# Kernel tuning notes

Measured on AMD Instinct MI355X. Metric: run time of the kernel, lower is better.

The kernel has to match this reference:

```python
import functools
import jax, jax.numpy as jnp
from jax import lax
import numpy as np

D_MODEL = 1024
BATCH = 32
SEQ = 256
DEPTH = 2
DEC_BATCH = 2
DEC_SEQ = 1024
PAST_LEN = 256

GRID_W = 64
DH = 64
H_A = 8
KV_A = 2
H_B = 8
H_C = 8
H_D = 8
KV_D = 2
D_MIX_EVEN = (H_A + H_B) * DH
D_MIX_ODD = (H_C + H_D) * DH
D_FF = 2816
ADA_CHUNKS = 9
QBLOCK = 128
MLSTM_CHUNK = 64
NA_KH = 8
NA_KW = 16
NA_SLAB = 2 * NA_KW
SWA_WIN = 128
ROPE_THETA = 10000.0
ROPE_FREQS = DH // 4
ATTN_SCALE = DH ** -0.5
NEG_INF = -1e30
EPS = 1e-6
EVEN_SIZES = (H_A * DH, KV_A * DH, KV_A * DH, H_B * DH, H_B * DH, H_B * DH, 4 * H_B, H_B * DH)
ODD_SIZES = (H_C * DH, H_C * DH, H_C * DH, H_D * DH, KV_D * DH, KV_D * DH)


def rms_norm(x, g):
    xf = x.astype(jnp.float32)
    y = xf * lax.rsqrt(jnp.mean(xf * xf, axis=-1, keepdims=True) + EPS)
    return (y * g.astype(jnp.float32)).astype(x.dtype)


def modulate(h, shift, scale):
    return h * (1 + scale) + shift


def adaln(cond, w, b):
    m = jax.nn.silu(cond) @ w + b
    m = m.reshape(-1, 1, ADA_CHUNKS, D_MODEL)
    return [m[:, :, i] for i in range(ADA_CHUNKS)]


def swiglu(h, w_in, w_out):
    g, u = jnp.split(h @ w_in, 2, axis=-1)
    return (jax.nn.silu(g) * u) @ w_out


def split_cols(p, sizes):
    return jnp.split(p, np.cumsum(sizes)[:-1].tolist(), axis=-1)


def axial_rope(L, dtype):
    t = jnp.arange(L)
    pos = jnp.stack([t // GRID_W, t % GRID_W], axis=-1).astype(jnp.float32)
    freqs = ROPE_THETA ** (-jnp.arange(ROPE_FREQS, dtype=jnp.float32) / ROPE_FREQS)
    ang = (pos[:, :, None] * freqs).reshape(L, 2 * ROPE_FREQS)
    return jnp.cos(ang)[:, None, :].astype(dtype), jnp.sin(ang)[:, None, :].astype(dtype)


def apply_rope(x, cos, sin):
    x1, x2 = jnp.split(x, 2, axis=-1)
    return jnp.concatenate([x1 * cos - x2 * sin, x2 * cos + x1 * sin], axis=-1)


def attend_dense(q, k, v, sink=None):
    B, L, H, dh = q.shape
    KV = k.shape[2]
    G = H // KV
    nb = L // QBLOCK
    qb = q.reshape(B, nb, QBLOCK, KV, G, dh).swapaxes(0, 1)

    def block(qblk):
        s = jnp.einsum('bqkgd,bskd->bkgqs', qblk, k).astype(jnp.float32) * ATTN_SCALE
        if sink is None:
            p = jax.nn.softmax(s, axis=-1)
        else:
            sk = jnp.broadcast_to(sink.astype(jnp.float32).reshape(KV, G, 1, 1), s.shape[:-1] + (1,))
            p = jax.nn.softmax(jnp.concatenate([sk, s], axis=-1), axis=-1)[..., 1:]
        return jnp.einsum('bkgqs,bskd->bqkgd', p.astype(v.dtype), v)

    o = lax.map(block, qb)
    return o.swapaxes(0, 1).reshape(B, L, H * dh)


def swa_latent(q, k, v, k_ctx, v_ctx, sink):
    B, L, H, dh = q.shape
    KV = k.shape[2]
    G = H // KV
    nb = L // QBLOCK
    span = QBLOCK + 2 * SWA_WIN
    pad = ((0, 0), (SWA_WIN, SWA_WIN), (0, 0), (0, 0))
    kidx = jnp.arange(nb)[:, None] * QBLOCK + jnp.arange(span)[None, :]
    kb = jnp.pad(k, pad)[:, kidx]
    vb = jnp.pad(v, pad)[:, kidx]
    qb = q.reshape(B, nb, QBLOCK, KV, G, dh)
    s_loc = jnp.einsum('bnqkgd,bnskd->bnkgqs', qb, kb).astype(jnp.float32) * ATTN_SCALE
    qpos = jnp.arange(L).reshape(nb, QBLOCK)
    kpos = kidx - SWA_WIN
    ok = ((kpos[:, None, :] >= 0) & (kpos[:, None, :] < L)
          & (jnp.abs(kpos[:, None, :] - qpos[:, :, None]) <= SWA_WIN))
    s_loc = jnp.where(ok[None, :, None, None], s_loc, NEG_INF)
    s_ctx = jnp.einsum('bnqkgd,bskd->bnkgqs', qb, k_ctx).astype(jnp.float32) * ATTN_SCALE
    sk = jnp.broadcast_to(sink.astype(jnp.float32).reshape(1, 1, KV, G, 1, 1), s_ctx.shape[:-1] + (1,))
    p = jax.nn.softmax(jnp.concatenate([sk, s_ctx, s_loc], axis=-1), axis=-1).astype(v.dtype)
    P = k_ctx.shape[1]
    o = (jnp.einsum('bnkgqs,bskd->bnqkgd', p[..., 1:1 + P], v_ctx)
         + jnp.einsum('bnkgqs,bnskd->bnqkgd', p[..., 1 + P:], vb))
    return o.reshape(B, L, H * dh)


def na_latent(q, k, v, k_ctx, v_ctx, rpb):
    B, L, H, dh = q.shape
    rows = L // GRID_W
    kh = min(NA_KH, rows)
    ncb = GRID_W // NA_KW
    r = jnp.arange(rows)
    row_idx = jnp.clip(r - kh // 2, 0, rows - kh)[:, None] + jnp.arange(kh)[None, :]
    qcol = jnp.arange(GRID_W).reshape(ncb, NA_KW)
    col_idx = (jnp.clip(jnp.arange(ncb) * NA_KW - NA_KW // 2, 0, GRID_W - NA_SLAB)[:, None]
               + jnp.arange(NA_SLAB)[None, :])
    win_start = jnp.clip(qcol - NA_KW // 2, 0, GRID_W - NA_KW)
    col_ok = ((col_idx[:, None, :] >= win_start[..., None])
              & (col_idx[:, None, :] < win_start[..., None] + NA_KW))
    mask = jnp.broadcast_to(col_ok[:, :, None, :], (ncb, NA_KW, kh, NA_SLAB)).reshape(ncb, NA_KW, kh * NA_SLAB)
    gi = row_idx[:, None, :, None]
    gj = col_idx[None, :, None, :]
    kg = k.reshape(B, rows, GRID_W, H, dh)[:, gi, gj].reshape(B, rows, ncb, kh * NA_SLAB, H, dh)
    vg = v.reshape(B, rows, GRID_W, H, dh)[:, gi, gj].reshape(B, rows, ncb, kh * NA_SLAB, H, dh)
    qg = q.reshape(B, rows, ncb, NA_KW, H, dh)
    s_win = jnp.einsum('brnqhd,brnshd->brnhqs', qg, kg).astype(jnp.float32) * ATTN_SCALE
    dy = row_idx - r[:, None] + (NA_KH - 1)
    dx = jnp.clip(col_idx[:, None, :] - qcol[..., None] + (NA_KW - 1), 0, 2 * NA_KW - 2)
    bias = rpb.astype(jnp.float32)[:, dy[:, None, None, :, None], dx[None, :, :, None, :]]
    bias = bias.transpose(1, 2, 0, 3, 4, 5).reshape(rows, ncb, H, NA_KW, kh * NA_SLAB)
    s_win = jnp.where(mask[None, None, :, None], s_win + bias[None], NEG_INF)
    s_ctx = jnp.einsum('brnqhd,bshd->brnhqs', qg, k_ctx).astype(jnp.float32) * ATTN_SCALE
    p = jax.nn.softmax(jnp.concatenate([s_ctx, s_win], axis=-1), axis=-1).astype(v.dtype)
    P = k_ctx.shape[1]
    o = (jnp.einsum('brnhqs,bshd->brnqhd', p[..., :P], v_ctx)
         + jnp.einsum('brnhqs,brnshd->brnqhd', p[..., P:], vg))
    return o.reshape(B, L, H * dh)


def mlstm_scan(q, k, v, i_pre, f_pre, C0, n0, m0):
    B, L, H, dh = q.shape
    nc = L // MLSTM_CHUNK
    f32 = jnp.float32

    def chunks(a):
        return a.astype(f32).reshape((B, nc, MLSTM_CHUNK) + a.shape[2:]).swapaxes(0, 1)

    xs = (chunks(q), chunks(k) * (dh ** -0.5), chunks(v), chunks(i_pre),
          chunks(jax.nn.log_sigmoid(f_pre.astype(f32))))
    tri = jnp.tril(jnp.ones((MLSTM_CHUNK, MLSTM_CHUNK), dtype=bool))

    def step(carry, xc):
        C, n, m = carry
        qc, kc, vc, li, lf = xc
        li = li.swapaxes(1, 2)
        b = jnp.cumsum(lf.swapaxes(1, 2), axis=-1)
        d = jnp.where(tri, b[..., :, None] - b[..., None, :] + li[..., None, :], -jnp.inf)
        inter = b + m[..., None]
        mt = jnp.maximum(inter, d.max(axis=-1))
        w = jnp.exp(d - mt[..., None]) * jnp.einsum('bthd,bshd->bhts', qc, kc)
        w_inter = jnp.exp(inter - mt)
        num = (jnp.einsum('bhts,bshd->bhtd', w, vc)
               + w_inter[..., None] * jnp.einsum('bthk,bhkv->bhtv', qc, C))
        den = w.sum(axis=-1) + w_inter * jnp.einsum('bthk,bhk->bht', qc, n)
        h = num / jnp.maximum(jnp.abs(den), jnp.exp(-mt))[..., None]
        b_last = b[..., -1]
        dec = b_last[..., None] - b + li
        m_new = jnp.maximum(b_last + m, dec.max(axis=-1))
        ws = jnp.exp(dec - m_new[..., None])
        wc = jnp.exp(b_last + m - m_new)
        C_new = wc[..., None, None] * C + jnp.einsum('bhs,bshk,bshv->bhkv', ws, kc, vc)
        n_new = wc[..., None] * n + jnp.einsum('bhs,bshk->bhk', ws, kc)
        return (C_new, n_new, m_new), h.swapaxes(1, 2)

    (C, n, m), hs = lax.scan(step, (C0.astype(f32), n0.astype(f32), m0.astype(f32)), xs)
    return hs.swapaxes(0, 1).reshape(B, L, H, dh), C, n, m


def mlstm_bidir(qb, kb, vb, gates, ob, head_g, C0, n0, m0):
    B, L = qb.shape[:2]
    flip = lambda a: a[:, ::-1]
    hf, Cf, nf, mf = mlstm_scan(qb, kb, vb, gates[:, :, 0], gates[:, :, 1], C0[:, 0], n0[:, 0], m0[:, 0])
    hb, Cb, nb_, mb = mlstm_scan(flip(qb), flip(kb), flip(vb), flip(gates[:, :, 2]), flip(gates[:, :, 3]),
                                 C0[:, 1], n0[:, 1], m0[:, 1])
    h = (hf + flip(hb)).astype(qb.dtype)
    y = jax.nn.sigmoid(ob) * rms_norm(h, head_g.reshape(H_B, DH)).reshape(B, L, H_B * DH)
    return y, jnp.stack([Cf, Cb], axis=1), jnp.stack([nf, nb_], axis=1), jnp.stack([mf, mb], axis=1)


def even_project(h, w_in, qk_g, gate_b):
    B, L, _ = h.shape
    qa, ka, va, qb, kb, vb, gates, ob = split_cols(h @ w_in, EVEN_SIZES)
    qa = rms_norm(qa.reshape(B, L, H_A, DH), qk_g[0])
    ka = rms_norm(ka.reshape(B, L, KV_A, DH), qk_g[1])
    va = va.reshape(B, L, KV_A, DH)
    heads = lambda a: a.reshape(B, L, H_B, DH)
    gates = (gates + gate_b).reshape(B, L, 4, H_B)
    return qa, ka, va, heads(qb), heads(kb), heads(vb), gates, ob


def even_mixer_context(h, params):
    w_in, w_out, qk_g, gate_b, head_g = params
    B = h.shape[0]
    qa, ka, va, qb, kb, vb, gates, ob = even_project(h, w_in, qk_g, gate_b)
    ya = attend_dense(qa, ka, va)
    C0 = jnp.zeros((B, 2, H_B, DH, DH), jnp.float32)
    n0 = jnp.zeros((B, 2, H_B, DH), jnp.float32)
    m0 = jnp.zeros((B, 2, H_B), jnp.float32)
    yb, C, n, m = mlstm_bidir(qb, kb, vb, gates, ob, head_g, C0, n0, m0)
    return jnp.concatenate([ya, yb], axis=-1) @ w_out, (ka, va, C, n, m)


def even_mixer_latent(h, params, cache):
    w_in, w_out, qk_g, gate_b, head_g = params
    k_ctx, v_ctx, C0, n0, m0 = cache
    L = h.shape[1]
    qa, ka, va, qb, kb, vb, gates, ob = even_project(h, w_in, qk_g, gate_b)
    cos, sin = axial_rope(L, qa.dtype)
    qa, ka = apply_rope(qa, cos, sin), apply_rope(ka, cos, sin)
    ya = attend_dense(qa, jnp.concatenate([k_ctx.astype(ka.dtype), ka], axis=1),
                      jnp.concatenate([v_ctx.astype(va.dtype), va], axis=1))
    yb = mlstm_bidir(qb, kb, vb, gates, ob, head_g, C0, n0, m0)[0]
    return jnp.concatenate([ya, yb], axis=-1) @ w_out, ()

# ... rest of the reference not shown
```

## Files before the change

kernel.hip:

```cpp
#include <hip/hip_runtime.h>
#include <hip/hip_cooperative_groups.h>
#include <cstdio>
namespace cg = cooperative_groups;

#ifndef REP_MASK
#define REP_MASK 0
#endif
#ifndef SINGLE_LAUNCH
#define SINGLE_LAUNCH 1
#endif

typedef unsigned short u16;
typedef __attribute__((ext_vector_type(8))) short bf16x8;
typedef __attribute__((ext_vector_type(4))) float f32x4;
typedef __attribute__((ext_vector_type(4))) unsigned u32x4;
#define LAS __attribute__((address_space(3)))

constexpr int D = 1024, NCTX = 8192, MTOK = 10240;
constexpr int DFF = 2816, NFF = 5632;
constexpr int P0N = 2848, P0P = 3072, P1N = 2304;
constexpr int PSTR = 2944;
constexpr float EPS = 1e-6f;

enum { I_XP = 0, I_XS, I_C0K, I_C0V, I_SC, I_SN, I_SM, I_NAK, I_NAV, I_SWK, I_SWV, I_C, I_CCTX, I_NF,
// ... 89 lines not shown
#pragma unroll
    for (int ps = 0; ps < 4; ++ps) {
      int k = r + ps * 16;
      float4 v = make_float4(0.f, 0.f, 0.f, 0.f);
      if (ok) v = *(const float4*)(W + (size_t)(kt * 64 + k) * N + src);
      float* tt = T + k * 65 + c;
      tt[0] = v.x; tt[1] = v.y; tt[2] = v.z; tt[3] = v.w;
    }
  }
  if (biasp && t < 192) T[4224 + t] = shp[(t >> 6) * 9216 + kt * 64 + (t & 63)];
  __syncthreads();
  if (valid && biasp && t < 192) {
    int a = t >> 6, c = t & 63;
    int src;
    if (perm == 1) src = ((nt & 3) < 2 ? 0 : DFF) + (nt >> 2) * 128 + (nt & 1) * 64 + c;
    else { int bj = (nt & 3) >> 1, wc = (nt & 1) * 2 + (c >> 5), w = c & 31; src = (nt >> 2) * 256 + wc * 64 + bj * 32 + w; }
    if (src < N) {
      const float* sh = T + 4224 + a * 64;
      float acc = 0.f;
#pragma unroll 16
      for (int k = 0; k < 64; ++k) acc += sh[k] * T[k * 65 + c];
      unsafeAtomicAdd(biasp + a * NFF + src, acc);
    }
  }
  if (valid) {
    int n = t >> 2, kp = t & 3;
    unsigned o[8];
#pragma unroll
    for (int i = 0; i < 8; ++i) {
      float a = T[(kp * 16 + 2 * i) * 65 + n], b = T[(kp * 16 + 2 * i + 1) * 65 + n];
      o[i] = pack2(a, b);
    }
    uint4* dst = (uint4*)(Wt + (size_t)(nt * 64 + n) * K + kt * 64 + kp * 16);
    dst[0] = make_uint4(o[0], o[1], o[2], o[3]);
    dst[1] = make_uint4(o[4], o[5], o[6], o[7]);
  }
  __syncthreads();
}

__device__ void adaln_unit(CP p, int u, float* sm, int t, bool valid) {
  int l = u / 144, cg_ = u % 144;
  if (!valid) { l = 0; cg_ = 0; }
  const float* W = p->in[(l ? I_L1 : I_L0) + L_ADAW];
  const float* B = p->in[(l ? I_L1 : I_L0) + L_ADAB];
  float* sc = sm;
  float* red = sm + 3072;
  for (int i = t; i < 3072; i += 256) {
    int cnd = i >> 10, k = i & 1023;
    float v = (cnd == 0) ? p->in[I_CCTX][k] : p->in[I_C][(cnd - 1) * 1024 + k];
    sc[i] = v / (1.f + expf(-v));
  }
  __syncthreads();
  int kp = t >> 4, c4 = t & 15;
  float acc[3][4];
#pragma unroll
  for (int a = 0; a < 3; ++a)
#pragma unroll
    for (int e = 0; e < 4; ++e) acc[a][e] = 0.f;
  for (int kk = 0; kk < 64; ++kk) {
    int k = kp * 64 + kk;
    float4 w = *(const float4*)(W + (size_t)k * 9216 + cg_ * 64 + c4 * 4);
#pragma unroll
    for (int a = 0; a < 3; ++a) {
      float s = sc[a * 1024 + k];
      acc[a][0] += s * w.x; acc[a][1] += s * w.y; acc[a][2] += s * w.z; acc[a][3] += s * w.w;
    }
  }
#pragma unroll
  for (int a = 0; a < 3; ++a)
#pragma unroll
    for (int e = 0; e < 4; ++e) red[(kp * 3 + a) * 64 + c4 * 4 + e] = acc[a][e];
  __syncthreads();
  if (valid && t < 192) {
    int a = t >> 6, col = t & 63;
    float s = 0.f;
    for (int q = 0; q < 16; ++q) s += red[(q * 3 + a) * 64 + col];
    s += B[cg_ * 64 + col];
    float* mod = (float*)(p->ws + OFF_MOD);
    mod[(l * 3 + a) * 9216 + cg_ * 64 + col] = s;
  }
  __syncthreads();
}

__device__ __forceinline__ void prep_a_phase(CP p, float* sm) {
  const int tid = get_tid(), half = tid >> 8, t = tid & 255;
  float* smh = sm + half * 8192;
  constexpr int U_CONV = 3328, U_ADA = 288, U_ROPE = 64;
  for (int ub = blockIdx.x * 2; ub < U_ADA; ub += gridDim.x * 2) {
    int u = ub + half;
    adaln_unit(p, u, smh, t, u < U_ADA);
  }
  for (int ub = blockIdx.x * 2; ub < U_CONV; ub += gridDim.x * 2) {
    int u = ub + half;
    bool valid = u < U_CONV;
    if (!valid) u = 0;
    const float* W; u16* Wt; int K, tt;
    if (u < 2816) {
      int mi = u / 704; tt = u % 704;
      int l = mi >> 1, f = mi & 1;
      W = p->in[(l ? I_L1 : I_L0) + (f ? L_F2O : L_F1O)];
      Wt = (u16*)(p->ws + OFF_WOUT + mi * SZ_WOUT);
      K = DFF;
    } else {
      int v = u - 2816; int l = v / 256; tt = v % 256;
      W = p->in[(l ? I_L1 : I_L0) + L_MO]; Wt = (u16*)(p->ws + OFF_WMO + (size_t)l * D * D * 2); K = 1024;
    }
    int nt = tt % 16, kt = tt / 16;
    conv_tile(W, K, 1024, Wt, 0, kt, nt, smh, t, valid, nullptr, nullptr);
  }
  for (int u = blockIdx.x; u < U_ROPE; u += gridDim.x) {
    int e = u * 512 + tid;
    int tk = e >> 5, i = e & 31;
    float pos = (i < 16) ? (float)(tk >> 6) : (float)(tk & 63);
    float fr = powf(10000.f, -(float)(i & 15) / 16.f);
    float ang = pos * fr;
    float* rc = (float*)(p->ws + OFF_ROPE);
    rc[e] = cosf(ang);
    rc[32768 + e] = sinf(ang);
  }
}

__device__ __forceinline__ void prep_b_phase(CP p, float* sm, const int dry) {
  const int tid = get_tid(), half = tid >> 8, t = tid & 255, lane = tid & 63, w = tid >> 6;
  float* smh = sm + half * 8192;
  const float* mod = (const float*)(p->ws + OFF_MOD);
  float* bias = (float*)(p->ws + OFF_BIAS);
  constexpr int U_CONV = 6976;
  for (int ub = blockIdx.x * 2; ub < U_CONV; ub += gridDim.x * 2) {
    int u = ub + half;
    bool valid = u < U_CONV;
    if (!valid) u = 0;
    const float* W; u16* Wt; int N, perm, tt, ntn, l, which;
    if (u < 5632) {
      int mi = u / 1408; tt = u % 1408;
      l = mi >> 1; int f = mi & 1; which = f ? 2 : 0;
      W = p->in[(l ? I_L1 : I_L0) + (f ? L_F2I : L_F1I)];
      Wt = (u16*)(p->ws + OFF_WIN + mi * SZ_WIN);
      N = NFF; perm = 1; ntn = 88;
    } else if (u < 6400) {
      tt = u - 5632; l = 0; which = 1; W = p->in[I_L0 + L_MI]; Wt = (u16*)(p->ws + OFF_WMI0); N = P0N; perm = 2; ntn = 48;
    } else {
      tt = u - 6400; l = 1; which = 1; W = p->in[I_L1 + L_MI]; Wt = (u16*)(p->ws + OFF_WMI1); N = P1N; perm = 2; ntn = 36;
    }
    int nt = tt % ntn, kt = tt / ntn;
    conv_tile(W, 1024, N, Wt, perm, kt, nt, smh, t, valid, mod + (l * 3) * 9216 + (3 * which) * 1024, dry ? nullptr : bias + (size_t)((l * 3 + which) * 3) * NFF);
  }
  {
    float* x = p->out + O_X;
    u16* xn = (u16*)(p->ws + OFF_XN);
    float* rowss = (float*)(p->ws + OFF_ROWSS);
    const float4* g = (const float4*)(p->in[I_L0 + L_NORM]);
    for (int row = blockIdx.x * 8 + w; row < MTOK; row += gridDim.x * 8) {
      const float4* src = (row < NCTX) ? (const float4*)(p->in[I_XP] + (size_t)row * D) : (const float4*)(p->in[I_XS] + (size_t)(row - NCTX) * D);
      float4* xr = (float4*)(x + (size_t)row * D);
      const float4* sc = (const float4*)(mod + (size_t)cond_of(row) * 9216 + 1024);
      float ss = 0.f;
#pragma unroll
      for (int i = 0; i < 4; ++i) {
        int q = lane + i * 64;
        float4 v = src[q];
        ss += v.x * v.x + v.y * v.y + v.z * v.z + v.w * v.w;
        xr[q] = v;
        float4 gg = g[q], s2 = sc[q];
        uint2 o = make_uint2(pack2(v.x * (gg.x * (1.f + s2.x)), v.y * (gg.y * (1.f + s2.y))), pack2(v.z * (gg.z * (1.f + s2.z)), v.w * (gg.w * (1.f + s2.w))));
        *(uint2*)(xn + (size_t)row * D + q * 4) = o;
      }
      ss = wave_sum(ss);
      if (lane == 0) rowss[row] = ss;
    }
  }
}

__device__ __forceinline__ void final_phase(CP p) {
  const int tid = get_tid(), lane = tid & 63, w = tid >> 6;
  float* x = p->out + O_X;
  const float* rowss = (const float*)(p->ws + OFF_ROWSS) + 6 * MTOK;
  const float4* g = (const float4*)p->in[I_NF];
  for (int row = blockIdx.x * 8 + w; row < MTOK; row += gridDim.x * 8) {
    float4* xr = (float4*)(x + (size_t)row * D);
    const float rstd = rsqrtf(rowss[row] * (1.f / 1024.f) + EPS);
#pragma unroll
    for (int i = 0; i < 4; ++i) {
      int q = lane + i * 64;
      float4 v = xr[q], gg = g[q];
      xr[q] = make_float4(v.x * rstd * gg.x, v.y * rstd * gg.y, v.z * rstd * gg.z, v.w * rstd * gg.w);
    }
  }
}

enum { EPI_SWIGLU = 0, EPI_RESID = 1, EPI_MIX0 = 2, EPI_MIX1 = 3 };
constexpr int BM = 256, BK = 64, HALF = 128, HT = HALF * BK, NXCD = 8, WGM = 8;

__device__ __forceinline__ int lds_byte(int r, int c) {
  int st = (r >> 4) * 2 + (c >> 5), rr = r & 15, cc = c & 31, ob = rr * 64 + cc * 2;
  return st * 1024 + (ob ^ (((ob >> 9) & 1) << 5));
}
__device__ __forceinline__ void stage_rc(int b, int& R, int& C) {
  int st = b / 1024, sb = b % 1024, swz = sb ^ (((sb >> 9) & 1) << 5);
  R = (st >> 1) * 16 + swz / 64; C = (st & 1) * 32 + (swz % 64) / 2;
}

template <int EPI>
__device__ __forceinline__ void gemm256_tile(CP p, const u16* A, const u16* Bt, const int K,
                                             const int brow, const int bcol, int l, int gchunk, float coef, int nid, u16* shm, const int tid) {
#define SAI(b, h) ((b) * 2 + (h))
#define SBI(b, h) (4 + (b) * 2 + (h))
#define STAGE(PI, BASE, br, kt) do { \
    const char* _gb = (const char*)(BASE) + ((long)(br) * K + (long)(kt) * BK) * 2; \
    char* _lp = (char*)shm + (PI) * (HT * 2) + wave_lds; \
    __builtin_amdgcn_global_load_lds((const unsigned*)(_gb + voff0), (LAS unsigned*)(_lp), 16, 0, 0); \
    __builtin_amdgcn_global_load_lds((const unsigned*)(_gb + (long)K * 128 + voff0), (LAS unsigned*)(_lp + 8192), 16, 0, 0); } while (0)
#define LDA(dst, PI) do { unsigned _o = sw_ + a_uni; asm volatile("" : "+v"(_o)); _o &= 0x23F0u; \
    _Pragma("unroll") for (int m = 0; m < 4; ++m) _Pragma("unroll") for (int k = 0; k < 2; ++k) \
      dst[m][k] = *reinterpret_cast<const bf16x8*>((const char*)shm + (PI) * (HT * 2) + m * 2048 + k * 1024 + _o); } while (0)
#define LDB(dst, PI) do { unsigned _o = sw_ + b_uni; asm volatile("" : "+v"(_o)); _o &= 0x33F0u; \
    _Pragma("unroll") for (int n = 0; n < 2; ++n) _Pragma("unroll") for (int k = 0; k < 2; ++k) \
      dst[n][k] = *reinterpret_cast<const bf16x8*>((const char*)shm + (PI) * (HT * 2) + n * 2048 + k * 1024 + _o); } while (0)
#define MMA(ai, bj, At_, Bt_) do { __builtin_amdgcn_s_setprio(1); \
    _Pragma("unroll") for (int m = 0; m < 4; ++m) _Pragma("unroll") for (int n = 0; n < 2; ++n) _Pragma("unroll") for (int k = 0; k < 2; ++k) \
      acc[ai][bj][m][n] = __builtin_amdgcn_mfma_f32_16x16x32_bf16(At_[m][k], Bt_[n][k], acc[ai][bj][m][n], 0, 0, 0); \
    __builtin_amdgcn_s_setprio(0); } while (0)
#define WAIT_V(n) asm volatile("s_waitcnt vmcnt(" #n ")" ::: "memory")
#define WAIT_L(n) asm volatile("s_waitcnt lgkmcnt(" #n ")" ::: "memory")
#define BAR __builtin_amdgcn_s_barrier()
#define SCHED __builtin_amdgcn_sched_barrier(0)
  const int wid = __builtin_amdgcn_readfirstlane(tid >> 6), lane = tid & 63, wr = wid >> 2, wc = wid & 3, fr = lane & 15, fq = lane >> 4;
  const int wave_lds = (wid & 7) * 1024;
  unsigned voff0;
// ... 127 lines not shown
    const float* rc = (const float*)(p->ws + OFF_ROPE);
    const float* rowss = (const float*)(p->ws + OFF_ROWSS) + (size_t)nid * MTOK;
    const float* bias = (const float*)(p->ws + OFF_BIAS) + (size_t)(nid * 3 + cond_of(brow)) * NFF;
    float bz[2][2];
#pragma unroll
    for (int bj = 0; bj < 2; ++bj)
#pragma unroll
      for (int n = 0; n < 2; ++n) { int col = c0 + bj * 32 + n * 16 + fr; bz[bj][n] = (col < ((EPI == EPI_MIX0) ? P0N : P1N)) ? bias[col] : 0.f; }
    bool do_norm = false, do_rope = false;
    const float* ng = nullptr;
    float* o32 = nullptr; int ostr = 0;
    bool elementwise = false;
    if (EPI == EPI_MIX0) {
      if (c0 < 512) { do_norm = true; ng = p->in[I_L0 + L_X0]; do_rope = !isctx; }
      else if (c0 < 640) { do_norm = true; ng = p->in[I_L0 + L_X0] + 64; do_rope = !isctx; if (isctx) { o32 = p->out + O_K0 + (c0 - 512); ostr = 128; } }
      else if (c0 < 768) { if (isctx) { o32 = p->out + O_V0 + (c0 - 640); ostr = 128; } }
      else if (c0 >= 2304) elementwise = true;
    } else {
      if (c0 < 512) {}
      else if (c0 < 1024) { if (isctx) { o32 = p->out + O_KC1 + (c0 - 512); ostr = 512; } }
      else if (c0 < 1536) { if (isctx) { o32 = p->out + O_VC1 + (c0 - 1024); ostr = 512; } }
      else if (c0 < 2048) { do_rope = !isctx; }
      else if (c0 < 2176) { do_rope = !isctx; if (isctx) { o32 = p->out + O_KD1 + (c0 - 2048); ostr = 128; } }
      else { if (isctx) { o32 = p->out + O_VD1 + (c0 - 2176); ostr = 128; } }
    }
    if (elementwise) {
      float* gates = (float*)(p->ws + OFF_GATES);
      const float* gb = p->in[I_L0 + L_X1];
#pragma unroll
      for (int ai = 0; ai < 2; ++ai)
#pragma unroll
        for (int m = 0; m < 4; ++m)
#pragma unroll
          for (int j = 0; j < 4; ++j) {
            int row = brow + ai * 128 + wr * 64 + m * 16 + fq * 4 + j;
            const float rstd = rsqrtf(rowss[row] * (1.f / 1024.f) + EPS);
#pragma unroll
            for (int bj = 0; bj < 2; ++bj)
#pragma unroll
              for (int n = 0; n < 2; ++n) {
                int col = c0 + bj * 32 + n * 16 + fr;
                float v = acc[ai][bj][m][n][j] * rstd + bz[bj][n];
                if (col < 2336) gates[(size_t)row * 32 + (col - 2304)] = v + gb[col - 2304];
                else if (col < P0N) proj[(size_t)row * PSTR + col] = f2bf(v);
              }
          }
    } else {
#pragma unroll
      for (int ai = 0; ai < 2; ++ai)
#pragma unroll
        for (int m = 0; m < 4; ++m)
#pragma unroll
          for (int j = 0; j < 4; ++j) {
            int row = brow + ai * 128 + wr * 64 + m * 16 + fq * 4 + j;
            const float rstd0 = rsqrtf(rowss[row] * (1.f / 1024.f) + EPS);
            float v0 = acc[ai][0][m][0][j] * rstd0 + bz[0][0], v1 = acc[ai][0][m][1][j] * rstd0 + bz[0][1];
            float v2 = acc[ai][1][m][0][j] * rstd0 + bz[1][0], v3 = acc[ai][1][m][1][j] * rstd0 + bz[1][1];
            if (do_norm) {
              float ss = v0 * v0 + v1 * v1 + v2 * v2 + v3 * v3;
              ss = grp16_sum(ss);
              float rstd = rsqrtf(ss * (1.f / 64.f) + EPS);
              v0 = v0 * rstd * ng[fr]; v1 = v1 * rstd * ng[16 + fr]; v2 = v2 * rstd * ng[32 + fr]; v3 = v3 * rstd * ng[48 + fr];
            }
            if (do_rope) {
              int tk = (row - NCTX) & 1023;
              float ca = rc[tk * 32 + fr], sa = rc[32768 + tk * 32 + fr];
              float cb = rc[tk * 32 + 16 + fr], sb = rc[32768 + tk * 32 + 16 + fr];
              float a0 = v0 * ca - v2 * sa, a2 = v2 * ca + v0 * sa;
              float a1 = v1 * cb - v3 * sb, a3 = v3 * cb + v1 * sb;
              v0 = a0; v1 = a1; v2 = a2; v3 = a3;
            }
            u16* pr = proj + (size_t)row * PSTR + c0 + fr;
            pr[0] = f2bf(v0); pr[16] = f2bf(v1); pr[32] = f2bf(v2); pr[48] = f2bf(v3);
            if (o32) {
              float* o = o32 + (size_t)row * ostr + fr;
              o[0] = v0; o[16] = v1; o[32] = v2; o[48] = v3;
            }
          }
    }
  }
}

template <int EPI>
__device__ __forceinline__ void gemm_phase(CP p, const u16* A, const u16* Bt, int K, int nN, int l, int gchunk, float coef, int nid, u16* smem) {
  const int tid = get_tid();
  const int nM = MTOK / BM, nwg = nM * nN;
  for (int t = blockIdx.x; t < nwg; t += gridDim.x) {
    int wgid = t;
    { int q = nwg / NXCD, r = nwg % NXCD, xcd = wgid % NXCD, off = wgid / NXCD;
      wgid = (xcd < r ? xcd * (q + 1) : r * (q + 1) + (xcd - r) * q) + off; }
    int nig = WGM * nN, gid = wgid / nig, fm = gid * WGM, gsz = min(nM - fm, WGM);
    int pm = fm + ((wgid % nig) % gsz), pn = (wgid % nig) / gsz;
    gemm256_tile<EPI>(p, A, Bt, K, pm * BM, pn * BM, l, gchunk, coef, nid, smem, tid);
  }
}

__device__ __forceinline__ void load_tile_bf16(float* dst, const u16* src, long rstride, float scale, int tid) {
  int r = tid >> 2, part = tid & 3;
  const uint4* s = (const uint4*)(src + (long)r * rstride + part * 16);
  uint4 a = s[0], b = s[1];
  float4* d = (float4*)(dst + r * TS + part * 16);
  d[0] = make_float4(bflo(a.x) * scale, bfhi(a.x) * scale, bflo(a.y) * scale, bfhi(a.y) * scale);
  d[1] = make_float4(bflo(a.z) * scale, bfhi(a.z) * scale, bflo(a.w) * scale, bfhi(a.w) * scale);
  d[2] = make_float4(bflo(b.x) * scale, bfhi(b.x) * scale, bflo(b.y) * scale, bfhi(b.y) * scale);
  d[3] = make_float4(bflo(b.z) * scale, bfhi(b.z) * scale, bflo(b.w) * scale, bfhi(b.w) * scale);
}
__device__ __forceinline__ void tile_ld_regs(const u16* src, long rstride, int tid, uint4& a, uint4& b) {
  int r = tid >> 2, part = tid & 3;
  const uint4* s = (const uint4*)(src + (long)r * rstride + part * 16);
  a = s[0]; b = s[1];
}
__device__ __forceinline__ void tile_st_regs(float* dst, int tid, const uint4& a, const uint4& b, float scale) {
  int r = tid >> 2, part = tid & 3;
  float4* d = (float4*)(dst + r * TS + part * 16);
  d[0] = make_float4(bflo(a.x) * scale, bfhi(a.x) * scale, bflo(a.y) * scale, bfhi(a.y) * scale);
  d[1] = make_float4(bflo(a.z) * scale, bfhi(a.z) * scale, bflo(a.w) * scale, bfhi(a.w) * scale);
  d[2] = make_float4(bflo(b.x) * scale, bfhi(b.x) * scale, bflo(b.y) * scale, bfhi(b.y) * scale);
  d[3] = make_float4(bflo(b.z) * scale, bfhi(b.z) * scale, bflo(b.w) * scale, bfhi(b.w) * scale);
}
__device__ __forceinline__ void load_tile_f32(float* dst, const float* src, long rstride, int tid) {
  int r = tid >> 2, part = tid & 3;
  const float4* s = (const float4*)(src + (long)r * rstride + part * 16);
  float4* d = (float4*)(dst + r * TS + part * 16);
  d[0] = s[0]; d[1] = s[1]; d[2] = s[2]; d[3] = s[3];
}
typedef __attribute__((ext_vector_type(2))) float f32x2;
__device__ __forceinline__ void qk_micro(const float* Qs, const float* Ks, int ty, int tx, float s[4][4]) {
  f32x2 s2[4][4];
#pragma unroll
  for (int i = 0; i < 4; ++i)
#pragma unroll
    for (int j = 0; j < 4; ++j) s2[i][j] = (f32x2){0.f, 0.f};
#pragma unroll 2
  for (int d4 = 0; d4 < 16; ++d4) {
    f32x4 q[4], k[4];
#pragma unroll
    for (int i = 0; i < 4; ++i) q[i] = *(const f32x4*)(Qs + (ty * 4 + i) * TS + d4 * 4);
#pragma unroll
    for (int j = 0; j < 4; ++j) k[j] = *(const f32x4*)(Ks + (tx + 16 * j) * TS + d4 * 4);
#pragma unroll
    for (int i = 0; i < 4; ++i)
#pragma unroll
      for (int j = 0; j < 4; ++j) {
        s2[i][j] += q[i].xy * k[j].xy;
        s2[i][j] += q[i].zw * k[j].zw;
      }
  }
#pragma unroll
  for (int i = 0; i < 4; ++i)
#pragma unroll
    for (int j = 0; j < 4; ++j) s[i][j] = s2[i][j].x + s2[i][j].y;
}
__device__ __forceinline__ void pv_micro(const float* Ps, const float* Vs, int ty, int tx, float o[4][4]) {
  f32x2 oa[4], ob[4];
#pragma unroll
  for (int i = 0; i < 4; ++i) { oa[i] = (f32x2){o[i][0], o[i][1]}; ob[i] = (f32x2){o[i][2], o[i][3]}; }
#pragma unroll 2
  for (int s4 = 0; s4 < 16; ++s4) {
    f32x4 pp[4], v[4];
#pragma unroll
    for (int i = 0; i < 4; ++i) pp[i] = *(const f32x4*)(Ps + (ty * 4 + i) * TS + s4 * 4);
#pragma unroll
    for (int q = 0; q < 4; ++q) v[q] = *(const f32x4*)(Vs + (s4 * 4 + q) * TS + tx * 4);
#pragma unroll
    for (int i = 0; i < 4; ++i)
#pragma unroll
      for (int q = 0; q < 4; ++q) {
        const float ps = pp[i][q];
        const f32x2 p2 = (f32x2){ps, ps};
        oa[i] += p2 * v[q].xy;
        ob[i] += p2 * v[q].zw;
      }
  }
#pragma unroll
  for (int i = 0; i < 4; ++i) { o[i][0] = oa[i].x; o[i][1] = oa[i].y; o[i][2] = ob[i].x; o[i][3] = ob[i].y; }
}

// ... 481 lines not shown
#define XB_TOP      3328
#define XB_TOPGEN   3392
#define XCD_BAR_WORDS 3456
#define XB_SPIN_CAP (1u << 22)
__device__ __forceinline__ unsigned xb_ld(unsigned* p) { return __hip_atomic_load(p, __ATOMIC_RELAXED, __HIP_MEMORY_SCOPE_AGENT); }
__device__ __forceinline__ unsigned xb_add(unsigned* p, unsigned v) { return __hip_atomic_fetch_add(p, v, __ATOMIC_RELAXED, __HIP_MEMORY_SCOPE_AGENT); }
__device__ __forceinline__ unsigned xb_xcc_id() { return (unsigned)__builtin_amdgcn_s_getreg((3 << 11) | 20) & 0xFu; }
#define XB_SPIN(cond, bar) do { unsigned _sp = 0; while (cond) { __builtin_amdgcn_s_sleep(1); \
    if ((++_sp & 255u) == 0u) { if (xb_ld(&(bar)[XB_TMO])) break; if (_sp > XB_SPIN_CAP) { atomicAdd(&(bar)[XB_TMO], 1u); break; } } } } while (0)
struct XcdBarrier { unsigned* bar; unsigned x; volatile LAS unsigned* st; };
__device__ __forceinline__ XcdBarrier xcd_barrier_post(unsigned* bar, volatile LAS unsigned* st) {
  XcdBarrier b; b.bar = bar; b.x = xb_xcc_id(); b.st = st;
  if (threadIdx.x == 0) (void)xb_add(&bar[XB_XCNT(b.x)], 1u);
  return b;
}
__device__ __forceinline__ void xcd_barrier_complete(unsigned* bar, unsigned x, unsigned& nloc, unsigned& nx) {
  const unsigned G = gridDim.x * gridDim.y * gridDim.z;
  unsigned sum, cnt, mine, sp = 0u;
  for (;;) {
    sum = 0u; cnt = 0u; mine = 0u;
#pragma unroll
    for (unsigned j = 0; j < 16; ++j) { const unsigned c = xb_ld(&bar[XB_XCNT(j)]); sum += c; cnt += (c > 0u) ? 1u : 0u; mine = (j == x) ? c : mine; }
    if (sum == G) break;
    __builtin_amdgcn_s_sleep(1);
    if ((++sp & 255u) == 0u) { if (xb_ld(&bar[XB_TMO])) break; if (sp > XB_SPIN_CAP) { atomicAdd(&bar[XB_TMO], 1u); break; } }
  }
  nloc = mine > 0u ? mine : 1u; nx = cnt > 0u ? cnt : 1u;
}
__device__ __forceinline__ void xcd_barrier(const XcdBarrier& b) {
  asm volatile("s_waitcnt vmcnt(0)" ::: "memory");
  __syncthreads();
  if (threadIdx.x == 0) {
    unsigned* bar = b.bar;
    __builtin_amdgcn_s_waitcnt(0);
    unsigned nloc = b.st[0], nx = b.st[1];
    if (nloc == 0u) { xcd_barrier_complete(bar, b.x, nloc, nx); b.st[0] = nloc; b.st[1] = nx; }
    const unsigned old = xb_add(&bar[XB_XSUB(b.x)], 1u);
    const unsigned gen = old / nloc;
    if (old + 1u == (gen + 1u) * nloc) {
      __builtin_amdgcn_fence(__ATOMIC_RELEASE, "agent");
      asm volatile("s_waitcnt vmcnt(0)" ::: "memory");
      const unsigned og = xb_add(&bar[XB_TOP], 1u);
      const unsigned tg = og / nx;
      if (og + 1u == (tg + 1u) * nx) xb_add(&bar[XB_TOPGEN], 1u);
      else XB_SPIN(xb_ld(&bar[XB_TOPGEN]) == tg, bar);
      __builtin_amdgcn_fence(__ATOMIC_ACQUIRE, "agent");
      xb_add(&bar[XB_XGEN(b.x)], 1u);
      asm volatile("s_waitcnt vmcnt(0)" ::: "memory");
    } else {
      XB_SPIN(xb_ld(&bar[XB_XGEN(b.x)]) == gen, bar);
      __builtin_amdgcn_fence(__ATOMIC_ACQUIRE, "agent");
      asm volatile("s_waitcnt vmcnt(0)" ::: "memory");
    }
  }
  __syncthreads();
}

constexpr int NPHASE = 18;
__device__ __forceinline__ void run_phase(CP p, int ph, char* smem, int* s_item, const int dry) {
  float* smf = (float*)smem;
  u16* smh = (u16*)smem;
  const u16* xn = (const u16*)(p->ws + OFF_XN);
  const u16* hp = (const u16*)(p->ws + OFF_HP);
  const u16* ymix = (const u16*)(p->ws + OFF_YMIX);
  if (ph == 0) { prep_a_phase(p, smf); return; }
  if (ph == 1) { prep_b_phase(p, smf, dry); return; }
  if (ph == 17) { final_phase(p); return; }
  const int l = (ph >= 10) ? 1 : 0;
  int q = ph - (l ? 10 : 2);
  if (l == 1 && q >= 4) q += 1;
  if (q == 0 || q == 6) {
    const int f = (q == 6) ? 1 : 0;
    gemm_phase<EPI_SWIGLU>(p, xn, (const u16*)(p->ws + OFF_WIN + (l * 2 + f) * SZ_WIN), 1024, 22, l, 0, 0.f, l * 3 + (f ? 2 : 0), smh);
    return;
  }
  if (q == 1 || q == 5 || q == 7) {
    const u16* A = (q == 5) ? ymix : hp;
    const u16* Bt = (q == 5) ? (const u16*)(p->ws + OFF_WMO + (size_t)l * D * D * 2)
                             : (const u16*)(p->ws + OFF_WOUT + (l * 2 + (q == 7 ? 1 : 0)) * SZ_WOUT);
    const int K = (q == 5) ? 1024 : DFF;
    const int gch = (q == 1) ? 2 : (q == 5 ? 5 : 8);
    const float coef = dry ? 0.f : ((q == 5) ? 1.f : 0.5f);
    const int nid_next = l * 3 + ((q == 1) ? 1 : (q == 5 ? 2 : 3));
    gemm_phase<EPI_RESID>(p, A, Bt, K, 4, l, gch, coef, dry ? 7 : nid_next, smh);
    return;
  }
  if (q == 2) {
    if (l == 0) gemm_phase<EPI_MIX0>(p, xn, (const u16*)(p->ws + OFF_WMI0), 1024, 12, l, 0, 0.f, 1, smh);
    else gemm_phase<EPI_MIX1>(p, xn, (const u16*)(p->ws + OFF_WMI1), 1024, 9, l, 0, 0.f, 4, smh);
    return;
  }
  if (q == 3) { if (l == 0) mix0_phase_a(p, smf, s_item, dry * 3); else mix1_phase(p, smf, s_item, dry * 3); return; }
  if (q == 4) { mix0_phase_b(p, smf, s_item, dry * 3); return; }
}

__global__ void __launch_bounds__(512, 2) mega(Params kp, int ph0, int ph1, int dry) {
  extern __shared__ __attribute__((aligned(16))) char smem[];
  int* s_item_p = (int*)(smem + SMEM_BYTES);
  uint4* xb_words_p = (uint4*)(smem + SMEM_BYTES + 16);
  if (threadIdx.x == 0) *xb_words_p = make_uint4(0u, 0u, 0u, 0u);
  __syncthreads();
  XcdBarrier xb = xcd_barrier_post((unsigned*)(kp.ws + OFF_BAR), (volatile LAS unsigned*)xb_words_p);
  if (ph1 < 0) cg::this_grid().sync();
  for (int ph = ph0; ph < ph1; ++ph) {
    if (ph > ph0) xcd_barrier(xb);
    CP p = (CP)__builtin_amdgcn_kernarg_segment_ptr();
    asm volatile("" : "+s"(p));
    run_phase(p, ph, smem, s_item_p, dry);
  }
}

extern "C" void kernel_launch(void* const* d_in, const int* in_sizes, int n_in, void* d_out, int out_size, void* d_ws,
                              size_t ws_size, hipStream_t stream) {
  static int grid_blocks = 0;
  if (!grid_blocks) {
    int dev = 0, cus = 0, per_cu = 0;
    hipGetDevice(&dev);
    hipDeviceGetAttribute(&cus, hipDeviceAttributeMultiprocessorCount, dev);
    hipFuncSetAttribute((const void*)mega, hipFuncAttributeMaxDynamicSharedMemorySize, DYN_LDS);
    hipOccupancyMaxActiveBlocksPerMultiprocessor(&per_cu, mega, NTH, DYN_LDS);
    if (per_cu > 1) per_cu = 1;
    if (per_cu < 1) per_cu = 1;
    grid_blocks = cus * per_cu;
  }
  if (ws_size < WS_TOTAL) fprintf(stderr, "workspace too small: %zu < %zu\n", ws_size, (size_t)WS_TOTAL);
  Params p{};
  for (int i = 0; i < 37; ++i) p.in[i] = (const float*)d_in[i];
  p.out = (float*)d_out;
  p.ws = (char*)d_ws;
  hipMemsetAsync((char*)d_ws + OFF_CTR, 0, ZERO_BYTES, stream);
#if SINGLE_LAUNCH
  int ph0 = 0, ph1 = NPHASE, dry = 0;
  void* args[] = {&p, &ph0, &ph1, &dry};
  hipError_t e = hipLaunchCooperativeKernel((void*)mega, dim3(grid_blocks), dim3(NTH), args, DYN_LDS, stream);
  if (e != hipSuccess) fprintf(stderr, "cooperative launch failed: %s (grid %d)\n", hipGetErrorString(e), grid_blocks);
#else
  for (int ph = 0; ph < NPHASE; ++ph) {
    mega<<<grid_blocks, NTH, DYN_LDS, stream>>>(p, ph, ph + 1, 0);
    const bool g1 = (ph == 2 || ph == 8 || ph == 10 || ph == 15), g2 = (ph == 3 || ph == 9 || ph == 11 || ph == 16);
    const bool mi = (ph == 4 || ph == 12), mo = (ph == 7 || ph == 14), mx = (ph == 5 || ph == 6 || ph == 13);
    if (((REP_MASK & 1) && g1) || ((REP_MASK & 2) && g2) || ((REP_MASK & 4) && (mi || mo)) || ((REP_MASK & 8) && mx) ||
        ((REP_MASK & 16) && ph == 0) || ((REP_MASK & 32) && ph == 1))
      mega<<<grid_blocks, NTH, DYN_LDS, stream>>>(p, ph, ph + 1, 1);
  }
#endif
}
```

Baseline: 1.768 ms.

## Defer weight conversions into idle blocks of layer-0 residual GEMM phases

The prep phases now convert only the weights the first GEMMs need (layer-0 FF1 in/out). The remaining conversions (layer-0 mixer and FF2, all of layer 1) run as side jobs inside the layer-0 residual GEMM phases, on blocks that have no GEMM tile (nwg = 40 residual tiles) or after a block's tiles finish. The aim is to shorten the serial prep phases by filling idle CUs in the under-occupied residual GEMMs. The risk is that the side work lengthens those phases, and correctness depends on the later phases only reading each converted weight after the phase that writes it.

Result: no change. 1.769 ms (+0.1%).

```diff
diff --git a/kernel.hip b/kernel.hip
--- a/kernel.hip
+++ b/kernel.hip
@@ -195,10 +195,65 @@
   __syncthreads();
 }
 
+__device__ __forceinline__ int conv_units_of(int l, int kind) {
+  return (kind == 0 || kind == 4) ? 1408 : ((kind == 1 || kind == 5) ? 704 : (kind == 3 ? 256 : (l ? 576 : 768)));
+}
+__device__ __forceinline__ void conv_job(CP p, int l, int kind, int tt, float* smh, int t, bool valid) {
+  const float* mod = (const float*)(p->ws + OFF_MOD);
+  float* bias = (float*)(p->ws + OFF_BIAS);
+  const float* W; u16* Wt; int K, N, perm, ntn, which = -1;
+  const int lb = l ? I_L1 : I_L0;
+  if (kind == 0 || kind == 4) {
+    const int f = kind == 4;
+    W = p->in[lb + (f ? L_F2I : L_F1I)]; Wt = (u16*)(p->ws + OFF_WIN + (l * 2 + f) * SZ_WIN);
+    K = 1024; N = NFF; perm = 1; ntn = 88; which = f ? 2 : 0;
+  } else if (kind == 1 || kind == 5) {
+    const int f = kind == 5;
+    W = p->in[lb + (f ? L_F2O : L_F1O)]; Wt = (u16*)(p->ws + OFF_WOUT + (l * 2 + f) * SZ_WOUT);
+    K = DFF; N = 1024; perm = 0; ntn = 16;
+  } else if (kind == 2) {
+    W = p->in[lb + L_MI]; Wt = (u16*)(p->ws + (l ? OFF_WMI1 : OFF_WMI0));
+    K = 1024; N = l ? P1N : P0N; perm = 2; ntn = l ? 36 : 48; which = 1;
+  } else {
+    W = p->in[lb + L_MO]; Wt = (u16*)(p->ws + OFF_WMO + (size_t)l * D * D * 2);
+    K = 1024; N = 1024; perm = 0; ntn = 16;
+  }
+  const int nt = tt % ntn, kt = tt / ntn;
+  const bool wb = which >= 0;
+  conv_tile(W, K, N, Wt, perm, kt, nt, smh, t, valid, wb ? mod + (l * 3) * 9216 + (3 * which) * 1024 : nullptr,
+            wb ? bias + (size_t)((l * 3 + which) * 3) * NFF : nullptr);
+}
+
+__device__ __forceinline__ void conv_side_job(CP p, int side, int nwg, float* sm) {
+  const int tid = get_tid(), half = tid >> 8, t = tid & 255;
+  float* smh = sm + half * 8192;
+  const int first = ((int)gridDim.x >= nwg + 32) ? nwg : 0;
+  const int nb = (int)gridDim.x - first;
+  if ((int)blockIdx.x < first) return;
+  const int U = (side == 1) ? 3136 : 5056;
+  for (int ub = ((int)blockIdx.x - first) * 2; ub < U; ub += nb * 2) {
+    int u = ub + half;
+    const bool valid = u < U;
+    if (!valid) u = 0;
+    int l, kind, tt;
+    if (side == 1) {
+      l = 0;
+      if (u < 768) { kind = 2; tt = u; } else if (u < 1024) { kind = 3; tt = u - 768; }
+      else if (u < 2432) { kind = 4; tt = u - 1024; } else { kind = 5; tt = u - 2432; }
+    } else {
+      l = 1;
+      if (u < 1408) { kind = 0; tt = u; } else if (u < 2112) { kind = 1; tt = u - 1408; }
+      else if (u < 2688) { kind = 2; tt = u - 2112; } else if (u < 2944) { kind = 3; tt = u - 2688; }
+      else if (u < 4352) { kind = 4; tt = u - 2944; } else { kind = 5; tt = u - 4352; }
+    }
+    conv_job(p, l, kind, tt, smh, t, valid);
+  }
+}
+
 __device__ __forceinline__ void prep_a_phase(CP p, float* sm) {
   const int tid = get_tid(), half = tid >> 8, t = tid & 255;
   float* smh = sm + half * 8192;
-  constexpr int U_CONV = 3328, U_ADA = 288, U_ROPE = 64;
+  constexpr int U_CONV = 704, U_ADA = 288, U_ROPE = 64;
   for (int ub = blockIdx.x * 2; ub < U_ADA; ub += gridDim.x * 2) {
     int u = ub + half;
     adaln_unit(p, u, smh, t, u < U_ADA);
@@ -207,19 +262,7 @@
     int u = ub + half;
     bool valid = u < U_CONV;
     if (!valid) u = 0;
-    const float* W; u16* Wt; int K, tt;
-    if (u < 2816) {
-      int mi = u / 704; tt = u % 704;
-      int l = mi >> 1, f = mi & 1;
-      W = p->in[(l ? I_L1 : I_L0) + (f ? L_F2O : L_F1O)];
-      Wt = (u16*)(p->ws + OFF_WOUT + mi * SZ_WOUT);
-      K = DFF;
-    } else {
-      int v = u - 2816; int l = v / 256; tt = v % 256;
-      W = p->in[(l ? I_L1 : I_L0) + L_MO]; Wt = (u16*)(p->ws + OFF_WMO + (size_t)l * D * D * 2); K = 1024;
-    }
-    int nt = tt % 16, kt = tt / 16;
-    conv_tile(W, K, 1024, Wt, 0, kt, nt, smh, t, valid, nullptr, nullptr);
+    conv_job(p, 0, 1, u, smh, t, valid);
   }
   for (int u = blockIdx.x; u < U_ROPE; u += gridDim.x) {
     int e = u * 512 + tid;
@@ -237,26 +280,12 @@
   const int tid = get_tid(), half = tid >> 8, t = tid & 255, lane = tid & 63, w = tid >> 6;
   float* smh = sm + half * 8192;
   const float* mod = (const float*)(p->ws + OFF_MOD);
-  float* bias = (float*)(p->ws + OFF_BIAS);
-  constexpr int U_CONV = 6976;
+  constexpr int U_CONV = 1408;
   for (int ub = blockIdx.x * 2; ub < U_CONV; ub += gridDim.x * 2) {
     int u = ub + half;
     bool valid = u < U_CONV;
     if (!valid) u = 0;
-    const float* W; u16* Wt; int N, perm, tt, ntn, l, which;
-    if (u < 5632) {
-      int mi = u / 1408; tt = u % 1408;
-      l = mi >> 1; int f = mi & 1; which = f ? 2 : 0;
-      W = p->in[(l ? I_L1 : I_L0) + (f ? L_F2I : L_F1I)];
-      Wt = (u16*)(p->ws + OFF_WIN + mi * SZ_WIN);
-      N = NFF; perm = 1; ntn = 88;
-    } else if (u < 6400) {
-      tt = u - 5632; l = 0; which = 1; W = p->in[I_L0 + L_MI]; Wt = (u16*)(p->ws + OFF_WMI0); N = P0N; perm = 2; ntn = 48;
-    } else {
-      tt = u - 6400; l = 1; which = 1; W = p->in[I_L1 + L_MI]; Wt = (u16*)(p->ws + OFF_WMI1); N = P1N; perm = 2; ntn = 36;
-    }
-    int nt = tt % ntn, kt = tt / ntn;
-    conv_tile(W, 1024, N, Wt, perm, kt, nt, smh, t, valid, mod + (l * 3) * 9216 + (3 * which) * 1024, dry ? nullptr : bias + (size_t)((l * 3 + which) * 3) * NFF);
+    conv_job(p, 0, 0, u, smh, t, valid);
   }
   {
     float* x = p->out + O_X;
@@ -550,7 +579,7 @@
 }
 
 template <int EPI>
-__device__ __forceinline__ void gemm_phase(CP p, const u16* A, const u16* Bt, int K, int nN, int l, int gchunk, float coef, int nid, u16* smem) {
+__device__ __forceinline__ void gemm_phase(CP p, const u16* A, const u16* Bt, int K, int nN, int l, int gchunk, float coef, int nid, u16* smem, int side = 0) {
   const int tid = get_tid();
   const int nM = MTOK / BM, nwg = nM * nN;
   for (int t = blockIdx.x; t < nwg; t += gridDim.x) {
@@ -561,6 +590,7 @@
     int pm = fm + ((wgid % nig) % gsz), pn = (wgid % nig) / gsz;
     gemm256_tile<EPI>(p, A, Bt, K, pm * BM, pn * BM, l, gchunk, coef, nid, smem, tid);
   }
+  if (EPI == EPI_RESID && side) { __syncthreads(); conv_side_job(p, side, nwg, (float*)smem); }
 }
 
 __device__ __forceinline__ void load_tile_bf16(float* dst, const u16* src, long rstride, float scale, int tid) {
@@ -1208,7 +1238,7 @@
     const int gch = (q == 1) ? 2 : (q == 5 ? 5 : 8);
     const float coef = dry ? 0.f : ((q == 5) ? 1.f : 0.5f);
     const int nid_next = l * 3 + ((q == 1) ? 1 : (q == 5 ? 2 : 3));
-    gemm_phase<EPI_RESID>(p, A, Bt, K, 4, l, gch, coef, dry ? 7 : nid_next, smh);
+    gemm_phase<EPI_RESID>(p, A, Bt, K, 4, l, gch, coef, dry ? 7 : nid_next, smh, (dry || l) ? 0 : (q == 1 ? 1 : (q == 7 ? 2 : 0)));
     return;
   }
   if (q == 2) {
```
